# Optimization experiments

Measured on AMD Instinct MI355X. Metric: run time of the kernel, lower is better.

## Reference

```python
"""One inference step of a hybrid diffusion / flow-matching trunk (DEPTH layers).

Each layer: adaLN-modulated pre-RMSNorm -> single combined input projection whose
columns are split between two parallel head groups (differential attention with
QK-norm and 2-D axial rotary on latent tokens; short gated depthwise width-3
convolution) -> concat -> one output projection -> gated residual; then an
adaLN-modulated pre-RMSNorm -> SwiGLU MLP with a centred depthwise width-3
convolution between up-projection and activation -> gated residual.
Context tokens use c_ctx for modulation and read only context tokens; latent
tokens use c and attend in one softmax to all latent keys plus all context keys.

Inputs:
  x_prompt (BATCH, SEQ, D_MODEL)         context tokens of group (i)
  x_sample (DEC_BATCH, DEC_SEQ, D_MODEL) noisy latent tokens of group (ii)
  cache_k  (DEC_BATCH, DEPTH, PAST_LEN, N_HEADS, 2, HEAD_DIM) cached context keys (QK-normed, no position)
  cache_v  (DEC_BATCH, DEPTH, PAST_LEN, N_HEADS, V_DIM)       cached context values
  c        (DEC_BATCH, D_MODEL) conditioning vectors, c_ctx (D_MODEL,) context modulation vector
  weights stacked over a leading DEPTH axis.
Returns (y_prompt, y_sample, new_k, new_v):
  y_prompt (BATCH, SEQ, D_MODEL), y_sample (DEC_BATCH, DEC_SEQ, D_MODEL),
  new_k (BATCH, DEPTH, SEQ, N_HEADS, 2, HEAD_DIM), new_v (BATCH, DEPTH, SEQ, N_HEADS, V_DIM).
"""
import math
import jax, jax.numpy as jnp
from jax import lax

D_MODEL = 1024
BATCH = 16
SEQ = 256
DEPTH = 2
DEC_BATCH = 2
DEC_SEQ = 2048
PAST_LEN = 256

GRID_W = 64
D_MIX = D_MODEL
D_ATTN = D_MIX // 2
D_CONV = D_MIX - D_ATTN
N_HEADS = 4
HEAD_DIM = D_ATTN // (2 * N_HEADS)
V_DIM = 2 * HEAD_DIM
CONV_W = 3
D_FF = 2816
ROPE_BASE = 10000.0
EPS = 1e-6
Q_BLOCK = 128
N_MOD = 6
D_IN = 3 * D_ATTN + 3 * D_CONV
SPLITS = (D_ATTN, 2 * D_ATTN, 3 * D_ATTN, 3 * D_ATTN + D_CONV, 3 * D_ATTN + 2 * D_CONV)


def _rmsnorm(x, g):
    xf = x.astype(jnp.float32)
    r = lax.rsqrt(jnp.mean(xf * xf, axis=-1, keepdims=True) + EPS)
    return (xf * r).astype(x.dtype) * g


def _dwconv3(u, w):
    up = jnp.pad(u, ((0, 0), (1, 1), (0, 0)))
    return up[:, :-2] * w[0] + up[:, 1:-1] * w[1] + up[:, 2:] * w[2]


def _grid_angles(n_tok):
    rows = n_tok // GRID_W
    row = jnp.repeat(jnp.arange(rows, dtype=jnp.float32), GRID_W)
    col = jnp.tile(jnp.arange(GRID_W, dtype=jnp.float32), rows)
    n_freq = HEAD_DIM // 4
    inv = ROPE_BASE ** (-jnp.arange(n_freq, dtype=jnp.float32) / n_freq)
    return row[:, None] * inv[None], col[:, None] * inv[None]


def _rot_axis(x, ang):
    half = x.shape[-1] // 2
    cos = jnp.cos(ang)[None, :, None, None, :].astype(x.dtype)
    sin = jnp.sin(ang)[None, :, None, None, :].astype(x.dtype)
    x1, x2 = x[..., :half], x[..., half:]
    return jnp.concatenate([x1 * cos - x2 * sin, x2 * cos + x1 * sin], axis=-1)


def _rope_2d(x, ang_row, ang_col):
    h = HEAD_DIM // 2
    return jnp.concatenate([_rot_axis(x[..., :h], ang_row), _rot_axis(x[..., h:], ang_col)], axis=-1)


def _diff_attention(q, k, v, lam):
    bsz, lq = q.shape[:2]
    nb = lq // Q_BLOCK
    qb = q.reshape(bsz, nb, Q_BLOCK, N_HEADS, 2, HEAD_DIM).transpose(1, 0, 2, 3, 4, 5)
    scale = HEAD_DIM ** -0.5

    def block(qblk):
        s = jnp.einsum('bqhsd,bkhsd->bhsqk', qblk, k).astype(jnp.float32) * scale
        p = jax.nn.softmax(s, axis=-1)
        a = p[:, :, 0] - lam * p[:, :, 1]
        return jnp.einsum('bhqk,bkhe->bqhe', a.astype(v.dtype), v)

    o = lax.map(block, qb)
    return o.transpose(1, 0, 2, 3, 4).reshape(bsz, lq, N_HEADS, V_DIM)


def setup_inputs(seed: int = 0) -> dict:
    key = jax.random.key(seed)
    ks = jax.random.split(key, 24)
    f32 = jnp.float32
    nrm = lambda k, shape, s: jax.random.normal(k, shape, f32) * s
    return {
        'x_prompt': nrm(ks[0], (BATCH, SEQ, D_MODEL), 1.0),
        'x_sample': nrm(ks[1], (DEC_BATCH, DEC_SEQ, D_MODEL), 1.0),
        'cache_k': nrm(ks[2], (DEC_BATCH, DEPTH, PAST_LEN, N_HEADS, 2, HEAD_DIM), 1.0),
        'cache_v': nrm(ks[3], (DEC_BATCH, DEPTH, PAST_LEN, N_HEADS, V_DIM), 1.0),
        'c': nrm(ks[4], (DEC_BATCH, D_MODEL), 1.0),
        'c_ctx': nrm(ks[5], (D_MODEL,), 1.0),
        'w_mod': nrm(ks[6], (DEPTH, D_MODEL, N_MOD * D_MODEL), D_MODEL ** -0.5),
        'b_mod': nrm(ks[7], (DEPTH, N_MOD * D_MODEL), 0.02),
        'norm1_g': 1.0 + nrm(ks[8], (DEPTH, D_MODEL), 0.02),
        'w_in': nrm(ks[9], (DEPTH, D_MODEL, D_IN), D_MODEL ** -0.5),
        'q_norm_g': 1.0 + nrm(ks[10], (DEPTH, HEAD_DIM), 0.02),
        'k_norm_g': 1.0 + nrm(ks[11], (DEPTH, HEAD_DIM), 0.02),
        'lambda_q1': nrm(ks[12], (DEPTH, HEAD_DIM), 0.1),
        'lambda_k1': nrm(ks[13], (DEPTH, HEAD_DIM), 0.1),
        'lambda_q2': nrm(ks[14], (DEPTH, HEAD_DIM), 0.1),
        'lambda_k2': nrm(ks[15], (DEPTH, HEAD_DIM), 0.1),
        'subln_g': 1.0 + nrm(ks[16], (DEPTH, V_DIM), 0.02),
        'conv_w': nrm(ks[17], (DEPTH, CONV_W, D_CONV), CONV_W ** -0.5),
        'conv_norm_g': 1.0 + nrm(ks[18], (DEPTH, D_CONV), 0.02),
        'w_out': nrm(ks[19], (DEPTH, D_MIX, D_MODEL), D_MIX ** -0.5),
        'norm2_g': 1.0 + nrm(ks[20], (DEPTH, D_MODEL), 0.02),
        'w_up': nrm(ks[21], (DEPTH, D_MODEL, 2 * D_FF), D_MODEL ** -0.5),
        'ffn_conv_w': nrm(ks[22], (DEPTH, CONV_W, 2 * D_FF), CONV_W ** -0.5),
        'w_down': nrm(ks[23], (DEPTH, D_FF, D_MODEL), D_FF ** -0.5),
    }


def reference(x_prompt, x_sample, cache_k, cache_v, c, c_ctx, w_mod, b_mod, norm1_g, w_in,
              q_norm_g, k_norm_g, lambda_q1, lambda_k1, lambda_q2, lambda_k2, subln_g,
              conv_w, conv_norm_g, w_out, norm2_g, w_up, ffn_conv_w, w_down):

    def layer(l, x, cvec, ctx_kv, ang):
        m = (jax.nn.silu(cvec) @ w_mod[l] + b_mod[l])[..., None, :]
        sh1, sc1, g1, sh2, sc2, g2 = jnp.split(m, N_MOD, axis=-1)
        h = _rmsnorm(x, norm1_g[l]) * (1 + sc1) + sh1
        bsz, n = x.shape[:2]
        q, k, v, bg, cg, xc = jnp.split(h @ w_in[l], SPLITS, axis=-1)
        q = _rmsnorm(q.reshape(bsz, n, N_HEADS, 2, HEAD_DIM), q_norm_g[l])
        k = _rmsnorm(k.reshape(bsz, n, N_HEADS, 2, HEAD_DIM), k_norm_g[l])
        v = v.reshape(bsz, n, N_HEADS, V_DIM)
        if ang is None:
            k_all, v_all = k, v
        else:
            q = _rope_2d(q, *ang)
            k = _rope_2d(k, *ang)
            k_all = jnp.concatenate([ctx_kv[0], k], axis=1)
            v_all = jnp.concatenate([ctx_kv[1], v], axis=1)
        lam_init = 0.8 - 0.6 * math.exp(-0.3 * l)
        f = lambda a: a.astype(jnp.float32)
        lam = (jnp.exp(jnp.sum(f(lambda_q1[l]) * f(lambda_k1[l])))
               - jnp.exp(jnp.sum(f(lambda_q2[l]) * f(lambda_k2[l]))) + lam_init)
        o = _diff_attention(q, k_all, v_all, lam)
        o = (_rmsnorm(o, subln_g[l]) * (1.0 - lam_init)).reshape(bsz, n, D_ATTN)
        y = _rmsnorm(bg * _dwconv3(cg * xc, conv_w[l]), conv_norm_g[l])
        x = x + g1 * (jnp.concatenate([o, y], axis=-1) @ w_out[l])
        h2 = _rmsnorm(x, norm2_g[l]) * (1 + sc2) + sh2
        a, b = jnp.split(_dwconv3(h2 @ w_up[l], ffn_conv_w[l]), 2, axis=-1)
        x = x + g2 * ((jax.nn.silu(a) * b) @ w_down[l])
        return x, k, v

    xp = x_prompt
    ks_new, vs_new = [], []
    for l in range(DEPTH):
        xp, k_l, v_l = layer(l, xp, c_ctx, None, None)
        ks_new.append(k_l)
        vs_new.append(v_l)
    y_prompt = xp
    new_k = jnp.stack(ks_new, axis=1)
    new_v = jnp.stack(vs_new, axis=1)

    ang = _grid_angles(x_sample.shape[1])
    xs = x_sample
    for l in range(DEPTH):
        xs, _, _ = layer(l, xs, c, (cache_k[:, l], cache_v[:, l]), ang)
    y_sample = xs

    return (y_prompt, y_sample, new_k, new_v)
```

## Files before the change

kernel.hip:

```cpp
#include <hip/hip_runtime.h>
#include <hip/hip_cooperative_groups.h>
#include <cstdio>
#include <cstdint>
#include <math.h>
namespace cg = cooperative_groups;
#define GAS __attribute__((address_space(1)))
#define LAS __attribute__((address_space(3)))
namespace pg8 {
#define PG8_LAS __attribute__((address_space(3)))
typedef unsigned short bf16_t;
typedef short bf16x8 __attribute__((ext_vector_type(8)));
typedef float f32x4 __attribute__((ext_vector_type(4)));
typedef unsigned u32x4 __attribute__((ext_vector_type(4)));
constexpr int BM = 256, BK = 64, HALF = 128, HTB = HALF * BK * 2  , STAGE_BYTES = 8 * HTB, NXCD = 8, WGM = 8;

__host__ __device__ __forceinline__ int lds_byte(int r, int c) { const int st = (r >> 4) * 2 + (c >> 5), rr = r & 15, cc = c & 31, ob = rr * 64 + cc * 2; return st * 1024 + (ob ^ (((ob >> 9) & 1) << 5)); }
__host__ __device__ __forceinline__ void stage_rc(int b, int& R, int& C) { const int st = b / 1024, sb = b % 1024, swz = sb ^ (((sb >> 9) & 1) << 5); R = (st >> 1) * 16 + swz / 64; C = (st & 1) * 32 + (swz % 64) / 2; }
__host__ __device__ __forceinline__ int perm32(int rho) { const int n = rho >> 4, i = rho & 15; return 8 * (i >> 2) + 4 * n + (i & 3); }

struct Unit { int pm, pn; };
struct Gemm { const bf16_t* A; const bf16_t* Bt; int M, N, K; };

struct StaticOrder {
    int nM, nN, nwg, G, c;
    __host__ __device__ void init(int M, int N, int G_, int c_) { nM = M / BM; nN = N / BM; nwg = nM * nN; G = G_; c = c_; }
    __host__ __device__ bool next(int i, Unit& u) const {
        const long L = (long)i * G + c; if (L >= nwg) return false;
        int wgid = (int)L; { const int q = nwg / NXCD, r = nwg % NXCD, xcd = wgid % NXCD, off = wgid / NXCD; wgid = (xcd < r ? xcd * (q + 1) : r * (q + 1) + (xcd - r) * q) + off; }
        const int nig = WGM * nN, gid = wgid / nig, fm = gid * WGM, gsz = (nM - fm) < WGM ? (nM - fm) : WGM;
        u.pm = fm + ((wgid % nig) % gsz); u.pn = (wgid % nig) / gsz; return true;
    }
    __device__ __forceinline__ int arow(int pm) const { return pm * BM; }
    __device__ __forceinline__ void a_ready(const Unit&) const {}
    __device__ __forceinline__ void done(const Unit&) const {}
};
struct OrderUp : StaticOrder {
    __device__ __forceinline__ int arow(int pm) const { return pm < 16 ? pm * BM : 4096 + ((pm - 16) / 9) * 2048 + ((pm - 16) % 9) * 254 - 1; }
};

__device__ __forceinline__ unsigned cvt_pk_bf16(float lo, float hi) { unsigned r; asm volatile("v_cvt_pk_bf16_f32 %0, %1, %2" : "=v"(r) : "v"(lo), "v"(hi)); return r; }
__device__ __forceinline__ u32x4 pair16(f32x4 v0, f32x4 v1) {
    const unsigned ax = cvt_pk_bf16(v0[0], v0[1]), ay = cvt_pk_bf16(v0[2], v0[3]), bx = cvt_pk_bf16(v1[0], v1[1]), by = cvt_pk_bf16(v1[2], v1[3]);
    const auto rx = __builtin_amdgcn_permlane16_swap(ax, bx, false, false); const auto ry = __builtin_amdgcn_permlane16_swap(ay, by, false, false);
    return (u32x4){rx[0], ry[0], rx[1], ry[1]};
}
__device__ __forceinline__ int pair16_col(int fq) { return 16 * (fq & 1) + 8 * (fq >> 1); }
__device__ __forceinline__ void unpair16(u32x4 q, f32x4& v0, f32x4& v1) {
    const auto rx = __builtin_amdgcn_permlane16_swap(q[0], q[2], false, false); const auto ry = __builtin_amdgcn_permlane16_swap(q[1], q[3], false, false);
    v0 = (f32x4){__uint_as_float(rx[0] << 16), __uint_as_float(rx[0] & 0xffff0000u), __uint_as_float(ry[0] << 16), __uint_as_float(ry[0] & 0xffff0000u)};
    v1 = (f32x4){__uint_as_float(rx[1] << 16), __uint_as_float(rx[1] & 0xffff0000u), __uint_as_float(ry[1] << 16), __uint_as_float(ry[1] & 0xffff0000u)};
}
template <int AI, int XIN, int OUT> struct EpiRes {
    static constexpr bool PERM = false, AFTER_DRAIN = false;
    const float* xin0; const float* xin1; bf16_t* xr; float* out; const float* gate;
    bf16_t* xa; const float* gnext; const float* scnext; float* rowss;
    struct Pre { u32x4 q[XIN == 1 ? AI : 1][4][2]; };
    __device__ __forceinline__ void pre(const Unit& u, int wr, int wc, int fr, int fq, Pre& p) const {
        if (XIN == 1) { const int r0 = u.pm * (AI * HALF), colp = u.pn * BM + wc * 32 + pair16_col(fq);
#pragma unroll
            for (int ai = 0; ai < AI; ++ai)
#pragma unroll
                for (int m = 0; m < 4; ++m)
#pragma unroll
                    for (int bj = 0; bj < 2; ++bj) p.q[ai][m][bj] = *(const u32x4*)(xr + (size_t)(r0 + ai * HALF + wr * 64 + m * 16 + fr) * 1024 + colp + bj * HALF); }
    }
    __device__ __forceinline__ void operator()(const f32x4 (&acc)[AI][2][4][2], const Unit& u, int wr, int wc, int fr_, int fq_, const Pre& pre) const {
        int fr = fr_, fq = fq_; asm volatile("" : "+v"(fr), "+v"(fq));
        const int r0 = u.pm * (AI * HALF);
        const float* xb = (r0 < 4096) ? xin0 + (size_t)r0 * 1024 : xin1 + (size_t)(r0 - 4096) * 1024;
        const int grp = (r0 < 4096) ? 0 : 1 + ((r0 - 4096) >> 11);
        const int col0 = u.pn * BM + wc * 32 + 4 * fq, colp = u.pn * BM + wc * 32 + pair16_col(fq);
        f32x4 gv[2][2], gs[2][2];
#pragma unroll
        for (int bj = 0; bj < 2; ++bj)
#pragma unroll
            for (int n = 0; n < 2; ++n) { const int c = col0 + bj * HALF + n * 16; gv[bj][n] = *(const f32x4*)(gate + (size_t)grp * 6144 + c);
                if (xa) gs[bj][n] = *(const f32x4*)(gnext + c) * (*(const f32x4*)(scnext + (size_t)grp * 6144 + c) + 1.f); else gs[bj][n] = gv[bj][n]; }
        f32x4 xin[XIN == 0 ? AI : 1][4][2][2];
        if (XIN == 0) {
#pragma unroll
            for (int ai = 0; ai < AI; ++ai)
#pragma unroll
                for (int m = 0; m < 4; ++m)
#pragma unroll
                    for (int bj = 0; bj < 2; ++bj) { const int rl = ai * HALF + wr * 64 + m * 16 + fr;
                        xin[ai][m][bj][0] = *(const f32x4*)(xb + (size_t)rl * 1024 + col0 + bj * HALF); xin[ai][m][bj][1] = *(const f32x4*)(xb + (size_t)rl * 1024 + col0 + bj * HALF + 16); } }
#pragma unroll
        for (int ai = 0; ai < AI; ++ai)
#pragma unroll
            for (int m = 0; m < 4; ++m) { const int rl = ai * HALF + wr * 64 + m * 16 + fr; float ssq = 0.f;
#pragma unroll
                for (int bj = 0; bj < 2; ++bj) { f32x4 xv[2], o[2], yv[2];
                    if (XIN == 0) { xv[0] = xin[XIN == 0 ? ai : 0][m][bj][0]; xv[1] = xin[XIN == 0 ? ai : 0][m][bj][1]; }
                    else unpair16(pre.q[ai][m][bj], xv[0], xv[1]);
#pragma unroll
                    for (int n = 0; n < 2; ++n) { o[n] = xv[n] + gv[bj][n] * acc[ai][bj][m][n];
                        if (OUT == 0) __builtin_nontemporal_store(o[n], (f32x4*)(out + (size_t)(r0 + rl) * 1024 + col0 + bj * HALF + n * 16));
                        if (xa) { ssq += (o[n][0] * o[n][0] + o[n][1] * o[n][1]) + (o[n][2] * o[n][2] + o[n][3] * o[n][3]); yv[n] = o[n] * gs[bj][n]; } }
                    if (OUT == 1) *(u32x4*)(xr + (size_t)(r0 + rl) * 1024 + colp + bj * HALF) = pair16(o[0], o[1]);
                    if (xa) *(u32x4*)(xa + (size_t)(r0 + rl) * 1024 + colp + bj * HALF) = pair16(yv[0], yv[1]); }
                if (xa) { ssq += __shfl_xor(ssq, 16); ssq += __shfl_xor(ssq, 32); if (fq == 0) atomicAdd(rowss + r0 + rl, ssq); } }
    }
};
typedef _Float16 h2_t __attribute__((ext_vector_type(2)));
template <int CTRL> __device__ __forceinline__ h2_t dpph(h2_t old, h2_t src) {
    return __builtin_bit_cast(h2_t, __builtin_amdgcn_update_dpp(__builtin_bit_cast(int, old), __builtin_bit_cast(int, src), CTRL, 0xf, 0xf, false)); }
__device__ __forceinline__ h2_t pkh(float a, float b) { return __builtin_bit_cast(h2_t, __builtin_amdgcn_cvt_pkrtz(a, b)); }
struct EpiSwiglu {
    static constexpr bool PERM = true, AFTER_DRAIN = false;
    const float* cw; bf16_t* act; PG8_LAS float* edge; const float* rowss; const float* bias;
    __device__ __forceinline__ void operator()(f32x4 (&acc)[2][2][4][2], const Unit& u, int wr, int wc, int fr_, int fq_) const {
        int fr = fr_, fq = fq_; asm volatile("" : "+v"(fr), "+v"(fq));
        int row0, vlo = 0, vhi = 256, olo = 0, ohi = 256;
        if (u.pm < 16) row0 = u.pm * 256;
        else { const int b = (u.pm - 16) / 9, i = (u.pm - 16) % 9, t0 = 254 * i - 1; row0 = 4096 + 2048 * b + t0; vlo = (i == 0) ? 1 : 0; vhi = (2048 - t0) < 256 ? (2048 - t0) : 256; olo = 1; ohi = vhi < 255 ? vhi : 255; }
        h2_t U[2][2][4][2][2];
        {
            const int grp = u.pm < 16 ? 0 : 1 + (u.pm - 16) / 9;
            const bool need_mask = vlo > 0 || vhi < 256;
            f32x4 bv[2][2];
#pragma unroll
            for (int bj = 0; bj < 2; ++bj)
#pragma unroll
                for (int n = 0; n < 2; ++n) bv[bj][n] = *(const f32x4*)(bias + (size_t)grp * 5632 + u.pn * BM + bj * HALF + wc * 32 + 8 * fq + 4 * n);
            if (!need_mask) {
#pragma unroll
                for (int ai = 0; ai < 2; ++ai)
#pragma unroll
                    for (int m = 0; m < 4; ++m) { const float rs = rsqrtf(rowss[row0 + ai * HALF + wr * 64 + m * 16 + fr] * (1.f / 1024.f) + 1e-6f);
#pragma unroll
                        for (int bj = 0; bj < 2; ++bj)
#pragma unroll
                            for (int n = 0; n < 2; ++n) { const f32x4 v = acc[ai][bj][m][n] * rs + bv[bj][n]; U[ai][bj][m][n][0] = pkh(v[0], v[1]); U[ai][bj][m][n][1] = pkh(v[2], v[3]); } }
            } else {
#pragma unroll
                for (int ai = 0; ai < 2; ++ai)
#pragma unroll
                    for (int m = 0; m < 4; ++m) { const int rho = ai * HALF + wr * 64 + m * 16 + fr; const bool ok = rho >= vlo && rho < vhi;
                        const float rs = rsqrtf(rowss[row0 + rho] * (1.f / 1024.f) + 1e-6f);
#pragma unroll
                        for (int bj = 0; bj < 2; ++bj)
#pragma unroll
                            for (int n = 0; n < 2; ++n) { f32x4 v = acc[ai][bj][m][n] * rs + bv[bj][n]; v[0] = ok ? v[0] : 0.f; v[1] = ok ? v[1] : 0.f; v[2] = ok ? v[2] : 0.f; v[3] = ok ? v[3] : 0.f;
                                U[ai][bj][m][n][0] = pkh(v[0], v[1]); U[ai][bj][m][n][1] = pkh(v[2], v[3]); } }
            }
        }
#pragma unroll
        for (int ai = 0; ai < 2; ++ai) { const int seg = ai * 2 + wr;
#pragma unroll
            for (int bj = 0; bj < 2; ++bj)
#pragma unroll
                for (int n = 0; n < 2; ++n) {
                    if (fr == 0)  { PG8_LAS h2_t* p = (PG8_LAS h2_t*)(edge + ((seg * 2 + 0) * 4 + wc) * 64 + (bj * 2 + n) * 16 + fq * 4); p[0] = U[ai][bj][0][n][0]; p[1] = U[ai][bj][0][n][1]; }
                    if (fr == 15) { PG8_LAS h2_t* p = (PG8_LAS h2_t*)(edge + ((seg * 2 + 1) * 4 + wc) * 64 + (bj * 2 + n) * 16 + fq * 4); p[0] = U[ai][bj][3][n][0]; p[1] = U[ai][bj][3][n][1]; } } }
        asm volatile("s_waitcnt lgkmcnt(0)" ::: "memory"); __builtin_amdgcn_s_barrier(); asm volatile("" ::: "memory");
        const int cj = u.pn * HALF + wc * 32 + 8 * fq;
        const h2_t zero2 = {(_Float16)0.f, (_Float16)0.f};
        uint2 keep[2][4];
#pragma unroll
        for (int n = 0; n < 2; ++n) {
            h2_t w[3][2][2];
#pragma unroll
            for (int tp = 0; tp < 3; ++tp)
#pragma unroll
                for (int bj = 0; bj < 2; ++bj) { const f32x4 wf = *(const f32x4*)(cw + tp * 5632 + bj * 2816 + cj + 4 * n); w[tp][bj][0] = pkh(wf[0], wf[1]); w[tp][bj][1] = pkh(wf[2], wf[3]); }
#pragma unroll
            for (int ai = 0; ai < 2; ++ai) { const int seg = ai * 2 + wr;
                h2_t above[2][2], below[2][2];
#pragma unroll
                for (int bj = 0; bj < 2; ++bj)
#pragma unroll
                    for (int p = 0; p < 2; ++p) {
                        above[bj][p] = seg > 0 ? ((const PG8_LAS h2_t*)(edge + (((seg - 1) * 2 + 1) * 4 + wc) * 64 + (bj * 2 + n) * 16 + fq * 4))[p] : zero2;
                        below[bj][p] = seg < 3 ? ((const PG8_LAS h2_t*)(edge + (((seg + 1) * 2 + 0) * 4 + wc) * 64 + (bj * 2 + n) * 16 + fq * 4))[p] : zero2; }
#pragma unroll
                for (int m = 0; m < 4; ++m) { const int rho = ai * HALF + wr * 64 + m * 16 + fr;
// ... 339 lines not shown
constexpr int NWAVES = 8;

__device__ __forceinline__ float bf2f(bf16_t v) { return __uint_as_float(((unsigned)v) << 16); }
__device__ __forceinline__ unsigned f2bf(float f) { unsigned u = __float_as_uint(f); return (u + 0x7fffu + ((u >> 16) & 1u)) >> 16; }
__device__ __forceinline__ unsigned pk2(float lo, float hi) { return f2bf(lo) | (f2bf(hi) << 16); }
__device__ __forceinline__ int grp_of(int r) { return r < NCTX ? 0 : 1 + ((r - NCTX) >> 11); }
__device__ __forceinline__ int krow_of(int r) { return r < NCTX ? r : NCTX + ((r - NCTX) >> 11) * 2304 + 256 + ((r - NCTX) & 2047); }
__device__ __forceinline__ float silu_f(float x) { return x / (1.f + expf(-x)); }
__device__ __forceinline__ float wave_sum(float v) {
#pragma unroll
    for (int o = 1; o < 64; o <<= 1) v += __shfl_xor(v, o);
    return v;
}
__device__ __forceinline__ float wave_max(float v) {
#pragma unroll
    for (int o = 1; o < 64; o <<= 1) v = fmaxf(v, __shfl_xor(v, o));
    return v;
}
#define LDS_WAIT() asm volatile("s_waitcnt lgkmcnt(0)" ::: "memory")

struct Args { const float* in[24]; float* out; unsigned char* ws; };
struct KA {
    __device__ __forceinline__ const float* operator[](int i) const { const __attribute__((address_space(4))) unsigned char* k = (const __attribute__((address_space(4))) unsigned char*)__builtin_amdgcn_kernarg_segment_ptr(); asm volatile("" : "+s"(k)); return ((const float* const __attribute__((address_space(4)))*)k)[i]; }
};
struct AV {
    KA in;
    __device__ __forceinline__ float* out_() const { return (float*)in[24]; }
    __device__ __forceinline__ unsigned char* ws_() const { return (unsigned char*)in[25]; }
};

__device__ __forceinline__ void p0_transpose_load(f32x4 (&wv)[8], const float* W, int N, int item, int lane) {
    const int nblk = N / 32, kb = item / nblk, nb = item % nblk, k0 = 64 * kb, n0 = 32 * nb;
#pragma unroll
    for (int i = 0; i < 8; ++i) wv[i] = __builtin_nontemporal_load((const f32x4*)&W[(size_t)(k0 + i * 8 + (lane >> 3)) * N + n0 + (lane & 7) * 4]);
}
template <int MAP> __device__ __forceinline__ void p0_transpose_item(const f32x4 (&wv)[8], int K, int N, bf16_t* WT, LAS float* scr, int item, int lane) {
    const int nblk = N / 32, kb = item / nblk, nb = item % nblk, k0 = 64 * kb, n0 = 32 * nb;
#pragma unroll
    for (int i = 0; i < 8; ++i) { LAS float* d = scr + (i * 8 + (lane >> 3)) * 33 + (lane & 7) * 4; d[0] = wv[i][0]; d[1] = wv[i][1]; d[2] = wv[i][2]; d[3] = wv[i][3]; }
    LDS_WAIT(); asm volatile("" ::: "memory");
    const int c = lane & 7;
#pragma unroll
    for (int j = 0; j < 4; ++j) { const int n = (lane >> 3) + 8 * j; const LAS float* s = scr + (8 * c) * 33 + n;
        v4u o; o.x = pk2(s[0 * 33], s[1 * 33]); o.y = pk2(s[2 * 33], s[3 * 33]); o.z = pk2(s[4 * 33], s[5 * 33]); o.w = pk2(s[6 * 33], s[7 * 33]);
        int prow = n0 + n; if (MAP == 1) { const int bj = prow / DFF, j = prow - bj * DFF; prow = (j >> 7) * 256 + bj * 128 + (j & 127); }
        if (MAP == 2) { if (prow < 1024) { const int w = prow & 255, d = w & 63; prow = (prow & ~255) + (d >> 5) * 128 + (w >> 6) * 32 + (d & 31); }
                        else if (prow >= 2048) { const int x = prow >= 2560, j = prow - (x ? 2560 : 2048); prow = (8 + (j >> 7)) * 256 + x * 128 + (j & 127); } }
        *(v4u*)(WT + (size_t)prow * K + k0 + 8 * c) = o; }
    LDS_WAIT(); asm volatile("" ::: "memory");
}

__device__ __forceinline__ void kmax_update(unsigned* p, float v) { atomicMax(p, __float_as_uint(v)); }
namespace pg8 {
template <int AI> struct EpiInProj {
    static constexpr bool PERM = false, AFTER_DRAIN = false;
    struct Pre {}; __device__ __forceinline__ void pre(const Unit&, int, int, int, int, Pre&) const {}
    int l; const float* qg; const float* kg; const float* rope; bf16_t* Q; bf16_t* K; bf16_t* V; bf16_t* BG; bf16_t* P; float* out; unsigned* kmax; const float* rowss; const float* bias;
    __device__ __forceinline__ void operator()(f32x4 (&acc)[AI][2][4][2], const Unit& u, int wr, int wc, int fr_, int fq_, const Pre&) const {
        int fr = fr_, fq = fq_; asm volatile("" : "+v"(fr), "+v"(fq));
        const int r0 = u.pm * (AI * HALF), pn = u.pn; const bool ctx = r0 < 4096;
        const int seqb = ctx ? 0 : (r0 - 4096) >> 11;
        { f32x4 bv[2][2];
#pragma unroll
          for (int bj = 0; bj < 2; ++bj)
#pragma unroll
              for (int n = 0; n < 2; ++n) bv[bj][n] = *(const f32x4*)(bias + (size_t)(ctx ? 0 : 1 + seqb) * 3072 + pn * BM + bj * HALF + wc * 32 + n * 16 + 4 * fq);
#pragma unroll
          for (int ai = 0; ai < AI; ++ai)
#pragma unroll
              for (int m = 0; m < 4; ++m) { const float rs = rsqrtf(rowss[r0 + ai * HALF + wr * 64 + m * 16 + fr] * (1.f / 1024.f) + EPS);
#pragma unroll
                  for (int bj = 0; bj < 2; ++bj)
#pragma unroll
                      for (int n = 0; n < 2; ++n) acc[ai][bj][m][n] = acc[ai][bj][m][n] * rs + bv[bj][n]; } }
        if (pn < 4) {
            const bool isk = pn >= 2; const float* gw = isk ? kg : qg;
            f32x4 g[2][2];
#pragma unroll
            for (int bj = 0; bj < 2; ++bj)
#pragma unroll
                for (int n = 0; n < 2; ++n) g[bj][n] = *(const f32x4*)(gw + 32 * bj + 16 * n + 4 * fq);
            const int cb = 256 * (pn & 1) + 64 * wc + 4 * fq;
            float kmx = 0.f;
            f32x4 rcs[AI][4][2][2];
            if (!ctx) {
#pragma unroll
                for (int ai = 0; ai < AI; ++ai)
#pragma unroll
                    for (int m = 0; m < 4; ++m) { const int t = (r0 + ai * HALF + wr * 64 + m * 16 + fr - 4096) & 2047;
#pragma unroll
                        for (int bj = 0; bj < 2; ++bj) { const int pos = bj ? (t & 63) : (t >> 6);
                            rcs[ai][m][bj][0] = *(const f32x4*)(rope + (pos * 16 + 4 * fq) * 2); rcs[ai][m][bj][1] = *(const f32x4*)(rope + (pos * 16 + 4 * fq) * 2 + 4); } } }
#pragma unroll
            for (int ai = 0; ai < AI; ++ai)
#pragma unroll
                for (int m = 0; m < 4; ++m) { const int row = r0 + ai * HALF + wr * 64 + m * 16 + fr;
                    float ss = 0.f;
#pragma unroll
                    for (int bj = 0; bj < 2; ++bj)
#pragma unroll
                        for (int n = 0; n < 2; ++n) { const f32x4 z = acc[ai][bj][m][n]; ss += (z[0] * z[0] + z[1] * z[1]) + (z[2] * z[2] + z[3] * z[3]); }
                    ss += __shfl_xor(ss, 16); ss += __shfl_xor(ss, 32);
                    const float rs = rsqrtf(ss * (1.f / 64.f) + EPS);
                    f32x4 v[2][2]; float kss = 0.f;
#pragma unroll
                    for (int bj = 0; bj < 2; ++bj)
#pragma unroll
                        for (int n = 0; n < 2; ++n) { v[bj][n] = acc[ai][bj][m][n] * rs * g[bj][n]; const f32x4 q = v[bj][n]; kss += (q[0] * q[0] + q[1] * q[1]) + (q[2] * q[2] + q[3] * q[3]); }
                    if (isk) { kss += __shfl_xor(kss, 16); kss += __shfl_xor(kss, 32); kmx = fmaxf(kmx, kss);
                        if (ctx) { float* nk = out + OUT_NK + ((size_t)((row >> 8) * 2 + l) * 256 + (row & 255)) * 512 + cb;
#pragma unroll
                            for (int bj = 0; bj < 2; ++bj)
#pragma unroll
                                for (int n = 0; n < 2; ++n) __builtin_nontemporal_store(v[bj][n], (f32x4*)(nk + 32 * bj + 16 * n)); } }
                    if (!ctx) {
#pragma unroll
                        for (int bj = 0; bj < 2; ++bj) {
                            const f32x4 cs0 = rcs[ai][m][bj][0], cs1 = rcs[ai][m][bj][1];
                            const float c[4] = {cs0[0], cs0[2], cs1[0], cs1[2]}, s[4] = {cs0[1], cs0[3], cs1[1], cs1[3]};
                            const f32x4 x1 = v[bj][0], x2 = v[bj][1];
#pragma unroll
                            for (int e = 0; e < 4; ++e) { v[bj][0][e] = x1[e] * c[e] - x2[e] * s[e]; v[bj][1][e] = x2[e] * c[e] + x1[e] * s[e]; } } }
                    const int krow = ctx ? row : 4096 + seqb * 2304 + 256 + ((row - 4096) & 2047);
                    bf16_t* dst = (isk ? K + (size_t)krow * 512 : Q + (size_t)row * 512) + cb;
#pragma unroll
                    for (int bj = 0; bj < 2; ++bj) { const u32x4 w = pair16(v[bj][0], v[bj][1]); *(u32x4*)(dst - 4 * fq + 32 * bj + pair16_col(fq)) = w; }
                }
            if (isk) {
                kmx = fmaxf(kmx, __shfl_xor(kmx, 1)); kmx = fmaxf(kmx, __shfl_xor(kmx, 2)); kmx = fmaxf(kmx, __shfl_xor(kmx, 4)); kmx = fmaxf(kmx, __shfl_xor(kmx, 8));
                if (fr == 0 && fq == 0) kmax_update(kmax + l * 256 + (ctx ? (r0 >> 8) : 16 + seqb) * 8 + 4 * (pn & 1) + wc, kmx);
            }
        } else if (pn < 8) {
            const bool isv = pn < 6; const int cb = 256 * (pn & 1) + wc * 32 + 4 * fq;
#pragma unroll
            for (int ai = 0; ai < AI; ++ai)
#pragma unroll
                for (int m = 0; m < 4; ++m) { const int row = r0 + ai * HALF + wr * 64 + m * 16 + fr;
                    const int krow = ctx ? row : 4096 + seqb * 2304 + 256 + ((row - 4096) & 2047);
                    bf16_t* dst = (isv ? V + (size_t)krow * 512 : BG + (size_t)row * 512) + cb;
                    float* nv = out + OUT_NV + ((size_t)((row >> 8) * 2 + l) * 256 + (row & 255)) * 512 + cb;
#pragma unroll
                    for (int bj = 0; bj < 2; ++bj) { const u32x4 w = pair16(acc[ai][bj][m][0], acc[ai][bj][m][1]); *(u32x4*)(dst - 4 * fq + 128 * bj + pair16_col(fq)) = w;
#pragma unroll
                        for (int n = 0; n < 2; ++n) if (isv && ctx) __builtin_nontemporal_store(acc[ai][bj][m][n], (f32x4*)(nv + 128 * bj + 16 * n)); } }
        } else {
            const int cb = 128 * (pn - 8) + wc * 32 + 4 * fq;
#pragma unroll
            for (int ai = 0; ai < AI; ++ai)
#pragma unroll
                for (int m = 0; m < 4; ++m) { const int row = r0 + ai * HALF + wr * 64 + m * 16 + fr;
                    { const u32x4 w = pair16(acc[ai][0][m][0] * acc[ai][1][m][0], acc[ai][0][m][1] * acc[ai][1][m][1]); *(u32x4*)(P + (size_t)row * 512 + cb - 4 * fq + pair16_col(fq)) = w; } }
        }
    }
};
}
__device__ __forceinline__ void phase_prologue(const AV a, LAS unsigned char* lds, int tid, int lane, int wave, int vcu, int G) {
    unsigned char* ws = a.ws_();
    const int bx = blockIdx.x;
    for (int it = bx; it < 256; it += G) {
        LAS float* sc = (LAS float*)lds;
        LAS float* red = (LAS float*)(lds + 12288);
        __syncthreads();
        for (int i = tid; i < 1024; i += 512) { sc[i] = silu_f(a.in[5][i]); sc[1024 + i] = silu_f(a.in[4][i]); sc[2048 + i] = silu_f(a.in[4][1024 + i]); }
        __syncthreads();
        const int l = it >> 7, n0 = (it & 127) * 48, ln = lane < 48 ? lane : 47;
        const float* wp = a.in[6] + (size_t)l * D * NMOD + (size_t)(wave * 128) * NMOD + n0 + ln;
        float a0 = 0.f, a1 = 0.f, a2 = 0.f;
#pragma unroll 32
        for (int k = 0; k < 128; ++k) { const float wv = __builtin_nontemporal_load(&wp[(size_t)k * NMOD]); const int kk = wave * 128 + k; a0 += sc[kk] * wv; a1 += sc[1024 + kk] * wv; a2 += sc[2048 + kk] * wv; }
        red[(wave * 3 + 0) * 64 + lane] = a0; red[(wave * 3 + 1) * 64 + lane] = a1; red[(wave * 3 + 2) * 64 + lane] = a2;
        __syncthreads();
        if (wave < 3 && lane < 48) {
            float s = 0.f;
#pragma unroll
            for (int w = 0; w < 8; ++w) s += red[(w * 3 + wave) * 64 + lane];
            ((float*)(ws + WS_MOD))[((size_t)l * 3 + wave) * NMOD + n0 + lane] = s + a.in[7][l * NMOD + n0 + lane];
        }
        __syncthreads();
    }
    if (bx == G - 1) {
        if (tid < 2) {
            const int l = tid; float s1 = 0.f, s2 = 0.f;
            for (int i = 0; i < 64; ++i) { s1 += a.in[12][l * 64 + i] * a.in[13][l * 64 + i]; s2 += a.in[14][l * 64 + i] * a.in[15][l * 64 + i]; }
            const float lam_init = 0.8f - 0.6f * expf(-0.3f * (float)l);
            float* lam = (float*)(ws + WS_LAM);
            lam[l * 2 + 0] = expf(s1) - expf(s2) + lam_init; lam[l * 2 + 1] = lam_init;
        }
        for (int i = tid; i < 512; i += 512) ((unsigned*)(ws + WS_KMAX))[i] = 0u;
        float* rope = (float*)(ws + WS_ROPE);
        for (int i = tid; i < 64 * 16; i += 512) {
            const int pos = i >> 4, f = i & 15;
            const float ang = (float)pos * powf(10000.f, -(float)f / 16.f);
            rope[i * 2 + 0] = cosf(ang); rope[i * 2 + 1] = sinf(ang);
        }
    }
    for (int i = bx * 512 + tid; i < 4 * RS_STRIDE; i += G * 512) ((float*)(ws + WS_ROWSS))[i] = 0.f;
    LAS float* scr = (LAS float*)(lds + wave * 16384);
    const int gw = vcu * NWAVES + wave, NGW = G * NWAVES;
    constexpr int I_IN = (D / 64) * (DIN / 32), I_OUT = (D / 64) * (D / 32), I_UP = (D / 64) * (DUP / 32), I_DN = (DFF / 64) * (D / 32), I_L = I_IN + I_OUT + I_UP + I_DN;
    auto fetch = [&](f32x4 (&wv)[8], int it) {
        const int l = it / I_L; int r = it % I_L;
        if (r < I_IN) { p0_transpose_load(wv, a.in[9] + (size_t)l * D * DIN, DIN, r, lane); return; } r -= I_IN;
        if (r < I_OUT) { p0_transpose_load(wv, a.in[19] + (size_t)l * D * D, D, r, lane); return; } r -= I_OUT;
        if (r < I_UP) { p0_transpose_load(wv, a.in[21] + (size_t)l * D * DUP, DUP, r, lane); return; } r -= I_UP;
        p0_transpose_load(wv, a.in[23] + (size_t)l * DFF * D, D, r, lane);
    };
    f32x4 nx[8];
    if (gw < 2 * I_L) fetch(nx, gw);
    for (int it = gw; it < 2 * I_L; it += NGW) {
        f32x4 cu[8];
#pragma unroll
        for (int i = 0; i < 8; ++i) cu[i] = nx[i];
        if (it + NGW < 2 * I_L) fetch(nx, it + NGW);
        const int l = it / I_L; int r = it % I_L;
        if (r < I_IN) { p0_transpose_item<2>(cu, D, DIN, (bf16_t*)(ws + WS_WIN) + (size_t)l * DIN * D, scr, r, lane); continue; } r -= I_IN;
        if (r < I_OUT) { p0_transpose_item<0>(cu, D, D, (bf16_t*)(ws + WS_WOUT) + (size_t)l * D * D, scr, r, lane); continue; } r -= I_OUT;
        if (r < I_UP) { p0_transpose_item<1>(cu, D, DUP, (bf16_t*)(ws + WS_WUP) + (size_t)l * DUP * D, scr, r, lane); continue; } r -= I_UP;
        p0_transpose_item<0>(cu, DFF, D, (bf16_t*)(ws + WS_WDN) + (size_t)l * D * DFF, scr, r, lane);
    }
}

__device__ __forceinline__ void phase_prep(const AV a, int lane, int gw, int NGW) {
    unsigned char* ws = a.ws_();
    constexpr int CH = 9, NCI = (DIN + CH - 1) / CH, NCU = (DUP + CH - 1) / CH, NCL = NCI + NCU;
    for (int c = gw; c < 2 * NCL; c += NGW) {
        const int l = c / NCL; int cc = c - l * NCL;
        const bool up = cc >= NCI; if (up) cc -= NCI;
        const int nrows = up ? DUP : DIN, q0 = cc * CH;
        const bf16_t* wt = (up ? (const bf16_t*)(ws + WS_WUP) + (size_t)l * DUP * D : (const bf16_t*)(ws + WS_WIN) + (size_t)l * DIN * D) + lane * 16;
        const float* sh = (const float*)(ws + WS_MOD) + (size_t)l * 3 * NMOD + (up ? 3 * D : 0) + lane * 16;
        v4u w[CH][2];
#pragma unroll
        for (int i = 0; i < CH; ++i) { const int q = q0 + i < nrows ? q0 + i : nrows - 1; w[i][0] = *(const v4u*)(wt + (size_t)q * D); w[i][1] = *(const v4u*)(wt + (size_t)q * D + 8); }
        f32x4 t[3][4];
#pragma unroll
        for (int g = 0; g < 3; ++g)
#pragma unroll
            for (int j = 0; j < 4; ++j) t[g][j] = *(const f32x4*)(sh + (size_t)g * NMOD + 4 * j);
        float* dst = (up ? (float*)(ws + WS_BIAS2) + (size_t)l * 3 * DUP : (float*)(ws + WS_BIAS1) + (size_t)l * 3 * DIN) + (size_t)(lane < 3 ? lane : 0) * nrows;
#pragma unroll
        for (int i = 0; i < CH; ++i) {
            float wv[16];
#pragma unroll
            for (int j = 0; j < 4; ++j) { wv[2 * j] = __uint_as_float(w[i][0][j] << 16); wv[2 * j + 1] = __uint_as_float(w[i][0][j] & 0xffff0000u); wv[8 + 2 * j] = __uint_as_float(w[i][1][j] << 16); wv[8 + 2 * j + 1] = __uint_as_float(w[i][1][j] & 0xffff0000u); }
            float s3[3];
#pragma unroll
            for (int g = 0; g < 3; ++g) { float acc = 0.f;
#pragma unroll
                for (int j = 0; j < 4; ++j) acc += t[g][j][0] * wv[4 * j] + t[g][j][1] * wv[4 * j + 1] + t[g][j][2] * wv[4 * j + 2] + t[g][j][3] * wv[4 * j + 3];
                s3[g] = wave_sum(acc); }
            if (lane < 3 && q0 + i < nrows) dst[q0 + i] = lane == 0 ? s3[0] : (lane == 1 ? s3[1] : s3[2]);
        }
    }
    const float* g1 = a.in[8];
    f32x4 gn[4];
#pragma unroll
    for (int j = 0; j < 4; ++j) gn[j] = *(const f32x4*)(g1 + 4 * lane + 256 * j);
    for (int rb = gw; rb < NTOK; rb += 4 * NGW) {
        f32x4 v[4][4], mul[4][4];
#pragma unroll
        for (int i = 0; i < 4; ++i) { const int r = rb + i * NGW < NTOK ? rb + i * NGW : rb;
            const float* x = r < NCTX ? a.in[0] + (size_t)r * D : a.in[1] + (size_t)(r - NCTX) * D;
            const float* sc = (const float*)(ws + WS_MOD) + (size_t)grp_of(r) * NMOD + D;
#pragma unroll
            for (int j = 0; j < 4; ++j) { v[i][j] = __builtin_nontemporal_load((const f32x4*)(x + 4 * lane + 256 * j)); mul[i][j] = *(const f32x4*)(sc + 4 * lane + 256 * j); } }
#pragma unroll
        for (int i = 0; i < 4; ++i)
#pragma unroll
            for (int j = 0; j < 4; ++j) { asm volatile("" : "+v"(v[i][j]), "+v"(mul[i][j])); }
#pragma unroll
        for (int i = 0; i < 4; ++i) { const int r = rb + i * NGW;
            if (r < NTOK) {
                float ss = 0.f;
#pragma unroll
                for (int j = 0; j < 4; ++j) ss += (v[i][j].x * v[i][j].x + v[i][j].y * v[i][j].y) + (v[i][j].z * v[i][j].z + v[i][j].w * v[i][j].w);
                ss = wave_sum(ss);
                if (lane == 0) ((float*)(ws + WS_ROWSS))[r] = ss;
                bf16_t* o = (bf16_t*)(ws + WS_XA) + (size_t)r * D;
#pragma unroll
                for (int j = 0; j < 4; ++j) { const int c = 4 * lane + 256 * j;
                    const f32x4 y = v[i][j] * gn[j] * (mul[i][j] + 1.f);
                    uint2 w2; w2.x = pk2(y.x, y.y); w2.y = pk2(y.z, y.w); *(uint2*)(o + c) = w2; } } }
    }
}

__device__ __forceinline__ void step_cache_rows(const AV a, int l, int lane, int gw, int NGW) {
    unsigned char* ws = a.ws_();
    for (int i = gw; i < 512; i += NGW) {
        const int b = i >> 8, pos = i & 255;
        const float* ck = a.in[2] + ((size_t)(b * 2 + l) * 256 + pos) * 512 + lane * 8;
        const float* cv = a.in[3] + ((size_t)(b * 2 + l) * 256 + pos) * 512 + lane * 8;
        const f32x4 k0 = __builtin_nontemporal_load((const f32x4*)ck), k1 = __builtin_nontemporal_load((const f32x4*)(ck + 4)), v0 = __builtin_nontemporal_load((const f32x4*)cv), v1 = __builtin_nontemporal_load((const f32x4*)(cv + 4));
        v4u kw, vw; kw.x = pk2(k0.x, k0.y); kw.y = pk2(k0.z, k0.w); kw.z = pk2(k1.x, k1.y); kw.w = pk2(k1.z, k1.w);
        vw.x = pk2(v0.x, v0.y); vw.y = pk2(v0.z, v0.w); vw.z = pk2(v1.x, v1.y); vw.w = pk2(v1.z, v1.w);
        float kss = (k0.x * k0.x + k0.y * k0.y) + (k0.z * k0.z + k0.w * k0.w) + (k1.x * k1.x + k1.y * k1.y) + (k1.z * k1.z + k1.w * k1.w);
        kss += __shfl_xor(kss, 1); kss += __shfl_xor(kss, 2); kss += __shfl_xor(kss, 4);
        if ((lane & 7) == 0) kmax_update((unsigned*)(ws + WS_KMAX) + l * 256 + (16 + b) * 8 + (lane >> 3), kss);
        *(v4u*)((bf16_t*)(ws + WS_K) + (size_t)(NCTX + b * 2304 + pos) * 512 + lane * 8) = kw;
        *(v4u*)((bf16_t*)(ws + WS_V) + (size_t)(NCTX + b * 2304 + pos) * 512 + lane * 8) = vw;
    }
}
// ... 309 lines not shown
```

Measured before the change: 690.7 us.

## Rebalance prologue weight transpose tail across waves and spread rope table

The prologue now issues the first weight-transpose fetch before the modulation GEMV loop, so the load overlaps that work. Transpose items are split into a full round handled per wave and a leftover tail, where each block's waves share one item through a smaller mini-transpose. This is meant to avoid a ragged last round. Rope table generation is spread across all blocks instead of the last block alone, and epilogue prefetches of residual inputs and rope coefficients are replaced by on-demand loads to reduce register pressure. Together these change load balance and register use at the cost of more code paths and possibly less latency hiding in the epilogues.

```diff
diff --git a/kernel.hip b/kernel.hip
--- a/kernel.hip
+++ b/kernel.hip
@@ -76,22 +76,13 @@
 #pragma unroll
             for (int n = 0; n < 2; ++n) { const int c = col0 + bj * HALF + n * 16; gv[bj][n] = *(const f32x4*)(gate + (size_t)grp * 6144 + c);
                 if (xa) gs[bj][n] = *(const f32x4*)(gnext + c) * (*(const f32x4*)(scnext + (size_t)grp * 6144 + c) + 1.f); else gs[bj][n] = gv[bj][n]; }
-        f32x4 xin[XIN == 0 ? AI : 1][4][2][2];
-        if (XIN == 0) {
-#pragma unroll
-            for (int ai = 0; ai < AI; ++ai)
-#pragma unroll
-                for (int m = 0; m < 4; ++m)
-#pragma unroll
-                    for (int bj = 0; bj < 2; ++bj) { const int rl = ai * HALF + wr * 64 + m * 16 + fr;
-                        xin[ai][m][bj][0] = *(const f32x4*)(xb + (size_t)rl * 1024 + col0 + bj * HALF); xin[ai][m][bj][1] = *(const f32x4*)(xb + (size_t)rl * 1024 + col0 + bj * HALF + 16); } }
 #pragma unroll
         for (int ai = 0; ai < AI; ++ai)
 #pragma unroll
             for (int m = 0; m < 4; ++m) { const int rl = ai * HALF + wr * 64 + m * 16 + fr; float ssq = 0.f;
 #pragma unroll
                 for (int bj = 0; bj < 2; ++bj) { f32x4 xv[2], o[2], yv[2];
-                    if (XIN == 0) { xv[0] = xin[XIN == 0 ? ai : 0][m][bj][0]; xv[1] = xin[XIN == 0 ? ai : 0][m][bj][1]; }
+                    if (XIN == 0) { xv[0] = *(const f32x4*)(xb + (size_t)rl * 1024 + col0 + bj * HALF); xv[1] = *(const f32x4*)(xb + (size_t)rl * 1024 + col0 + bj * HALF + 16); }
                     else unpair16(pre.q[ai][m][bj], xv[0], xv[1]);
 #pragma unroll
                     for (int n = 0; n < 2; ++n) { o[n] = xv[n] + gv[bj][n] * acc[ai][bj][m][n];
@@ -597,15 +588,6 @@
                 for (int n = 0; n < 2; ++n) g[bj][n] = *(const f32x4*)(gw + 32 * bj + 16 * n + 4 * fq);
             const int cb = 256 * (pn & 1) + 64 * wc + 4 * fq;
             float kmx = 0.f;
-            f32x4 rcs[AI][4][2][2];
-            if (!ctx) {
-#pragma unroll
-                for (int ai = 0; ai < AI; ++ai)
-#pragma unroll
-                    for (int m = 0; m < 4; ++m) { const int t = (r0 + ai * HALF + wr * 64 + m * 16 + fr - 4096) & 2047;
-#pragma unroll
-                        for (int bj = 0; bj < 2; ++bj) { const int pos = bj ? (t & 63) : (t >> 6);
-                            rcs[ai][m][bj][0] = *(const f32x4*)(rope + (pos * 16 + 4 * fq) * 2); rcs[ai][m][bj][1] = *(const f32x4*)(rope + (pos * 16 + 4 * fq) * 2 + 4); } } }
 #pragma unroll
             for (int ai = 0; ai < AI; ++ai)
 #pragma unroll
@@ -628,10 +610,10 @@
                             for (int bj = 0; bj < 2; ++bj)
 #pragma unroll
                                 for (int n = 0; n < 2; ++n) __builtin_nontemporal_store(v[bj][n], (f32x4*)(nk + 32 * bj + 16 * n)); } }
-                    if (!ctx) {
-#pragma unroll
-                        for (int bj = 0; bj < 2; ++bj) {
-                            const f32x4 cs0 = rcs[ai][m][bj][0], cs1 = rcs[ai][m][bj][1];
+                    if (!ctx) { const int t = (row - 4096) & 2047;
+#pragma unroll
+                        for (int bj = 0; bj < 2; ++bj) { const int pos = bj ? (t & 63) : (t >> 6);
+                            const f32x4 cs0 = *(const f32x4*)(rope + (pos * 16 + 4 * fq) * 2), cs1 = *(const f32x4*)(rope + (pos * 16 + 4 * fq) * 2 + 4);
                             const float c[4] = {cs0[0], cs0[2], cs1[0], cs1[2]}, s[4] = {cs0[1], cs0[3], cs1[1], cs1[3]};
                             const f32x4 x1 = v[bj][0], x2 = v[bj][1];
 #pragma unroll
@@ -669,9 +651,35 @@
     }
 };
 }
+template <int MAP> __device__ __forceinline__ void p0_transpose_mini(const float* W, int K, int N, bf16_t* WT, LAS float* scr, int item, int lane, int w) {
+    const int nblk = N / 32, kb = item / nblk, nb = item % nblk, k0 = 64 * kb, n0 = 32 * nb;
+    const f32x4 v = __builtin_nontemporal_load((const f32x4*)&W[(size_t)(k0 + 8 * w + (lane >> 3)) * N + n0 + (lane & 7) * 4]);
+    { LAS float* d = scr + (8 * w + (lane >> 3)) * 33 + (lane & 7) * 4; d[0] = v[0]; d[1] = v[1]; d[2] = v[2]; d[3] = v[3]; }
+    LDS_WAIT(); asm volatile("" ::: "memory");
+    { const int n = lane & 31; const LAS float* s = scr + (8 * w) * 33 + n;
+      if (lane < 32) {
+        v4u o; o.x = pk2(s[0 * 33], s[1 * 33]); o.y = pk2(s[2 * 33], s[3 * 33]); o.z = pk2(s[4 * 33], s[5 * 33]); o.w = pk2(s[6 * 33], s[7 * 33]);
+        int prow = n0 + n; if (MAP == 1) { const int bj = prow / DFF, j = prow - bj * DFF; prow = (j >> 7) * 256 + bj * 128 + (j & 127); }
+        if (MAP == 2) { if (prow < 1024) { const int ww = prow & 255, d = ww & 63; prow = (prow & ~255) + (d >> 5) * 128 + (ww >> 6) * 32 + (d & 31); }
+                        else if (prow >= 2048) { const int x = prow >= 2560, j = prow - (x ? 2560 : 2048); prow = (8 + (j >> 7)) * 256 + x * 128 + (j & 127); } }
+        *(v4u*)(WT + (size_t)prow * K + k0 + 8 * w) = o; } }
+    LDS_WAIT(); asm volatile("" ::: "memory");
+}
 __device__ __forceinline__ void phase_prologue(const AV a, LAS unsigned char* lds, int tid, int lane, int wave, int vcu, int G) {
     unsigned char* ws = a.ws_();
     const int bx = blockIdx.x;
+    const int gw = vcu * NWAVES + wave, NGW = G * NWAVES;
+    constexpr int I_IN = (D / 64) * (DIN / 32), I_OUT = (D / 64) * (D / 32), I_UP = (D / 64) * (DUP / 32), I_DN = (DFF / 64) * (D / 32), I_L = I_IN + I_OUT + I_UP + I_DN;
+    const int FULL = (2 * I_L / NGW) * NGW;
+    auto fetch = [&](f32x4 (&wv)[8], int it) {
+        const int l = it / I_L; int r = it % I_L;
+        if (r < I_IN) { p0_transpose_load(wv, a.in[9] + (size_t)l * D * DIN, DIN, r, lane); return; } r -= I_IN;
+        if (r < I_OUT) { p0_transpose_load(wv, a.in[19] + (size_t)l * D * D, D, r, lane); return; } r -= I_OUT;
+        if (r < I_UP) { p0_transpose_load(wv, a.in[21] + (size_t)l * D * DUP, DUP, r, lane); return; } r -= I_UP;
+        p0_transpose_load(wv, a.in[23] + (size_t)l * DFF * D, D, r, lane);
+    };
+    f32x4 nx[8];
+    if (gw < FULL) fetch(nx, gw);
     for (int it = bx; it < 256; it += G) {
         LAS float* sc = (LAS float*)lds;
         LAS float* red = (LAS float*)(lds + 12288);
@@ -681,7 +689,7 @@
         const int l = it >> 7, n0 = (it & 127) * 48, ln = lane < 48 ? lane : 47;
         const float* wp = a.in[6] + (size_t)l * D * NMOD + (size_t)(wave * 128) * NMOD + n0 + ln;
         float a0 = 0.f, a1 = 0.f, a2 = 0.f;
-#pragma unroll 32
+#pragma unroll
         for (int k = 0; k < 128; ++k) { const float wv = __builtin_nontemporal_load(&wp[(size_t)k * NMOD]); const int kk = wave * 128 + k; a0 += sc[kk] * wv; a1 += sc[1024 + kk] * wv; a2 += sc[2048 + kk] * wv; }
         red[(wave * 3 + 0) * 64 + lane] = a0; red[(wave * 3 + 1) * 64 + lane] = a1; red[(wave * 3 + 2) * 64 + lane] = a2;
         __syncthreads();
@@ -702,36 +710,34 @@
             lam[l * 2 + 0] = expf(s1) - expf(s2) + lam_init; lam[l * 2 + 1] = lam_init;
         }
         for (int i = tid; i < 512; i += 512) ((unsigned*)(ws + WS_KMAX))[i] = 0u;
-        float* rope = (float*)(ws + WS_ROPE);
-        for (int i = tid; i < 64 * 16; i += 512) {
-            const int pos = i >> 4, f = i & 15;
-            const float ang = (float)pos * powf(10000.f, -(float)f / 16.f);
-            rope[i * 2 + 0] = cosf(ang); rope[i * 2 + 1] = sinf(ang);
-        }
+    }
+    { float* rope = (float*)(ws + WS_ROPE);
+      const int per = (64 * 16 + G - 1) / G, i = bx * per + tid;
+      if (tid < per && i < 64 * 16) {
+          const int pos = i >> 4, f = i & 15;
+          const float ang = (float)pos * powf(10000.f, -(float)f / 16.f);
+          rope[i * 2 + 0] = cosf(ang); rope[i * 2 + 1] = sinf(ang);
+      }
     }
     for (int i = bx * 512 + tid; i < 4 * RS_STRIDE; i += G * 512) ((float*)(ws + WS_ROWSS))[i] = 0.f;
     LAS float* scr = (LAS float*)(lds + wave * 16384);
-    const int gw = vcu * NWAVES + wave, NGW = G * NWAVES;
-    constexpr int I_IN = (D / 64) * (DIN / 32), I_OUT = (D / 64) * (D / 32), I_UP = (D / 64) * (DUP / 32), I_DN = (DFF / 64) * (D / 32), I_L = I_IN + I_OUT + I_UP + I_DN;
-    auto fetch = [&](f32x4 (&wv)[8], int it) {
-        const int l = it / I_L; int r = it % I_L;
-        if (r < I_IN) { p0_transpose_load(wv, a.in[9] + (size_t)l * D * DIN, DIN, r, lane); return; } r -= I_IN;
-        if (r < I_OUT) { p0_transpose_load(wv, a.in[19] + (size_t)l * D * D, D, r, lane); return; } r -= I_OUT;
-        if (r < I_UP) { p0_transpose_load(wv, a.in[21] + (size_t)l * D * DUP, DUP, r, lane); return; } r -= I_UP;
-        p0_transpose_load(wv, a.in[23] + (size_t)l * DFF * D, D, r, lane);
-    };
-    f32x4 nx[8];
-    if (gw < 2 * I_L) fetch(nx, gw);
-    for (int it = gw; it < 2 * I_L; it += NGW) {
+    for (int it = gw; it < FULL; it += NGW) {
         f32x4 cu[8];
 #pragma unroll
         for (int i = 0; i < 8; ++i) cu[i] = nx[i];
-        if (it + NGW < 2 * I_L) fetch(nx, it + NGW);
+        if (it + NGW < FULL) fetch(nx, it + NGW);
         const int l = it / I_L; int r = it % I_L;
         if (r < I_IN) { p0_transpose_item<2>(cu, D, DIN, (bf16_t*)(ws + WS_WIN) + (size_t)l * DIN * D, scr, r, lane); continue; } r -= I_IN;
         if (r < I_OUT) { p0_transpose_item<0>(cu, D, D, (bf16_t*)(ws + WS_WOUT) + (size_t)l * D * D, scr, r, lane); continue; } r -= I_OUT;
         if (r < I_UP) { p0_transpose_item<1>(cu, D, DUP, (bf16_t*)(ws + WS_WUP) + (size_t)l * DUP * D, scr, r, lane); continue; } r -= I_UP;
         p0_transpose_item<0>(cu, DFF, D, (bf16_t*)(ws + WS_WDN) + (size_t)l * D * DFF, scr, r, lane);
+    }
+    for (int it = FULL + vcu; it < 2 * I_L; it += G) {
+        const int l = it / I_L; int r = it % I_L;
+        if (r < I_IN) { p0_transpose_mini<2>(a.in[9] + (size_t)l * D * DIN, D, DIN, (bf16_t*)(ws + WS_WIN) + (size_t)l * DIN * D, scr, r, lane, wave); continue; } r -= I_IN;
+        if (r < I_OUT) { p0_transpose_mini<0>(a.in[19] + (size_t)l * D * D, D, D, (bf16_t*)(ws + WS_WOUT) + (size_t)l * D * D, scr, r, lane, wave); continue; } r -= I_OUT;
+        if (r < I_UP) { p0_transpose_mini<1>(a.in[21] + (size_t)l * D * DUP, D, DUP, (bf16_t*)(ws + WS_WUP) + (size_t)l * DUP * D, scr, r, lane, wave); continue; } r -= I_UP;
+        p0_transpose_mini<0>(a.in[23] + (size_t)l * DFF * D, DFF, D, (bf16_t*)(ws + WS_WDN) + (size_t)l * D * DFF, scr, r, lane, wave);
     }
 }
 
```

Result: no change. 690.1 us (-0.1%).
